# Kernel tuning notes

Hardware: AMD Instinct MI355X
Metric: run time of the kernel (lower is better)

The kernel has to match this reference:

```python
import jax, jax.numpy as jnp
from jax import lax

D_MODEL = 1024
BATCH = 32
SEQ = 256
DEPTH = 2
DEC_BATCH = 4
DEC_SEQ = 4096
PAST_LEN = 512

GRID_W = 64
D_FF = 4 * D_MODEL
EPS = 1e-6
D_RNN = D_MODEL // 2
RNN_BLOCKS = 8
RNN_BLOCK = D_RNN // RNN_BLOCKS
CONV_W = 4
LRU_C = 8.0
D_POOL = D_MODEL // 2
POOL_WINDOWS = (2, 4, 8, 16)
POOL_GROUP = D_POOL // len(POOL_WINDOWS)
N_HEADS = 16
QK_NOPE = 64
QK_ROPE = 32
V_HEAD = 64
Q_RANK = 384
KV_RANK = 256
ROPE_BASE = 10000.0
Q_BLOCK = 128


def rms_norm(x, g):
    xf = x.astype(jnp.float32)
    y = xf * lax.rsqrt(jnp.mean(xf * xf, axis=-1, keepdims=True) + EPS)
    return (y * g.astype(jnp.float32)).astype(x.dtype)


def adaln(cond, w_mod, b_mod):
    m = jax.nn.silu(cond) @ w_mod + b_mod
    return [t[:, None, :] for t in jnp.split(m, 6, axis=-1)]


def modulate(x, g, shift, scale):
    return rms_norm(x, g) * (1 + scale) + shift


def sq_relu_mlp(h, w1, w2):
    return jnp.square(jax.nn.relu(h @ w1)) @ w2


def dwconv_centred(x, w, b):
    S = x.shape[1]
    left = CONV_W // 2
    xp = jnp.pad(x, ((0, 0), (left, CONV_W - 1 - left), (0, 0)))
    return b + sum(xp[:, k:k + S] * w[k] for k in range(CONV_W))


def rglru_scan(xc, w_a, b_a, w_i, b_i, lam, h0, reverse):
    B, S, _ = xc.shape
    xf = xc.astype(jnp.float32)
    xb = xf.reshape(B, S, RNN_BLOCKS, RNN_BLOCK)
    r = jax.nn.sigmoid(jnp.einsum('bsni,nij->bsnj', xb, w_a).reshape(B, S, D_RNN) + b_a)
    i = jax.nn.sigmoid(jnp.einsum('bsni,nij->bsnj', xb, w_i).reshape(B, S, D_RNN) + b_i)
    log_a = LRU_C * r * jax.nn.log_sigmoid(lam.astype(jnp.float32))
    a = jnp.exp(log_a)
    u = jnp.sqrt(-jnp.expm1(2.0 * log_a)) * (i * xf)
    if reverse:
        a, u = jnp.flip(a, axis=1), jnp.flip(u, axis=1)
    u = u.at[:, 0].add(a[:, 0] * h0.astype(jnp.float32))

    def combine(lhs, rhs):
        a1, b1 = lhs
        a2, b2 = rhs
        return a1 * a2, a2 * b1 + b2

    _, h = lax.associative_scan(combine, (a, u), axis=1)
    h_last = h[:, -1]
    if reverse:
        h = jnp.flip(h, axis=1)
    return h, h_last


def multiscale_pool(xp, w_pool, s_pool):
    B, S, _ = xp.shape
    xf = xp.astype(jnp.float32)
    cs = jnp.pad(jnp.cumsum(xf, axis=1), ((0, 0), (1, 0), (0, 0)))
    t = jnp.arange(S)
    outs = []
    for gi, w in enumerate(POOL_WINDOWS):
        left = w // 2
        right = w - 1 - left
        lo = jnp.maximum(t - left, 0)
        hi = jnp.minimum(t + right, S - 1) + 1
        sl = slice(gi * POOL_GROUP, (gi + 1) * POOL_GROUP)
        csg = cs[..., sl]
        mean = (csg[:, hi] - csg[:, lo]) / (hi - lo).astype(jnp.float32)[None, :, None]
        outs.append(mean - xf[..., sl])
    d = jnp.stack(outs, axis=2)
    y = jnp.einsum('bsgc,gcd->bsgd', d, w_pool).reshape(B, S, D_POOL)
    return (y * s_pool).astype(xp.dtype)


def lru_pool_mixer(h, p, h0_fwd, h0_bwd):
    z = h @ p['w_in']
    xr, gate, xpool = jnp.split(z, [D_RNN, 2 * D_RNN], axis=-1)
    xc = dwconv_centred(xr, p['conv_w'], p['conv_b'])
    hf, hf_last = rglru_scan(xc, p['lru_w_a'][0], p['lru_b_a'][0], p['lru_w_i'][0], p['lru_b_i'][0],
                             p['lru_lam'][0], h0_fwd, False)
    hb, hb_last = rglru_scan(xc, p['lru_w_a'][1], p['lru_b_a'][1], p['lru_w_i'][1], p['lru_b_i'][1],
                             p['lru_lam'][1], h0_bwd, True)
    y_rnn = (hf + hb).astype(h.dtype) * jax.nn.gelu(gate)
    y_pool = multiscale_pool(xpool, p['pool_w'], p['pool_scale'])
    out = jnp.concatenate([y_rnn, y_pool], axis=-1) @ p['w_out']
    return out, jnp.stack([hf_last, hb_last], axis=1)


def axial_angles(S):
    rows = S // GRID_W
    row = jnp.broadcast_to(jnp.arange(rows)[:, None], (rows, GRID_W)).reshape(-1).astype(jnp.float32)
    col = jnp.broadcast_to(jnp.arange(GRID_W)[None, :], (rows, GRID_W)).reshape(-1).astype(jnp.float32)
    half = QK_ROPE // 2
    inv = ROPE_BASE ** (-jnp.arange(0, half, 2, dtype=jnp.float32) / half)
    return row[:, None] * inv, col[:, None] * inv


def rope_rotate(x, ang):
    x1, x2 = jnp.split(x, 2, axis=-1)
    cos, sin = jnp.cos(ang), jnp.sin(ang)
    return jnp.concatenate([x1 * cos - x2 * sin, x2 * cos + x1 * sin], axis=-1)


def rope2d(x, ang_r, ang_c):
    xf = x.astype(jnp.float32)
    half = QK_ROPE // 2
    return jnp.concatenate([rope_rotate(xf[..., :half], ang_r),
                            rope_rotate(xf[..., half:], ang_c)], axis=-1).astype(x.dtype)


def mla_project(h, p):
    B, S, _ = h.shape
    z = h @ p['w_in']
    cq, ckv, kpe = jnp.split(z, [Q_RANK, Q_RANK + KV_RANK], axis=-1)
    q = (rms_norm(cq, p['g_q']) @ p['w_qb']).reshape(B, S, N_HEADS, QK_NOPE + QK_ROPE)
    return q[..., :QK_NOPE], q[..., QK_NOPE:], rms_norm(ckv, p['g_kv']), kpe


def mla_expand(ckv, w_kvb):
    B, S, _ = ckv.shape
    kv = (ckv @ w_kvb).reshape(B, S, N_HEADS, QK_NOPE + V_HEAD)
    return kv[..., :QK_NOPE], kv[..., QK_NOPE:]


def attend_blocked(q_nope, q_pe, k_nope, k_pe, v):
    B, S, H, _ = q_nope.shape
    nb = S // Q_BLOCK
    scale = (QK_NOPE + QK_ROPE) ** -0.5

    def block(args):
        qn, qp = args
        s = (jnp.einsum('bqhd,bkhd->bhqk', qn, k_nope)
             + jnp.einsum('bqhr,bkr->bhqk', qp, k_pe)).astype(jnp.float32) * scale
        pr = jax.nn.softmax(s, axis=-1).astype(v.dtype)
        return jnp.einsum('bhqk,bkhd->bqhd', pr, v)

    def to_blocks(t):
        return jnp.moveaxis(t.reshape(B, nb, Q_BLOCK, *t.shape[2:]), 1, 0)

    o = lax.map(block, (to_blocks(q_nope), to_blocks(q_pe)))
    return jnp.moveaxis(o, 0, 1).reshape(B, S, H * V_HEAD)


def mla_context(h, p):
    q_nope, q_pe, ckv, kpe = mla_project(h, p)
    k_nope, v = mla_expand(ckv, p['w_kvb'])
    o = attend_blocked(q_nope, q_pe, k_nope, kpe, v)
    return o @ p['w_out'], ckv, kpe


def mla_latent(h, p, ctx_ckv, ctx_kpe):
    S = h.shape[1]
    q_nope, q_pe, ckv, kpe = mla_project(h, p)
    ang_r, ang_c = axial_angles(S)
    q_pe = rope2d(q_pe, ang_r[:, None, :], ang_c[:, None, :])
    kpe = rope2d(kpe, ang_r, ang_c)
    k_lat, v_lat = mla_expand(ckv, p['w_kvb'])
    k_ctx, v_ctx = mla_expand(ctx_ckv.astype(h.dtype), p['w_kvb'])
    k_nope = jnp.concatenate([k_lat, k_ctx], axis=1)
    k_pe = jnp.concatenate([kpe, ctx_kpe.astype(h.dtype)], axis=1)
    v = jnp.concatenate([v_lat, v_ctx], axis=1)
    o = attend_blocked(q_nope, q_pe, k_nope, k_pe, v)
    return o @ p['w_out']


def setup_inputs(seed: int = 0) -> dict:
    key = jax.random.key(seed)
    ks = iter(jax.random.split(key, 64))
    nrm = lambda shape, s: jax.random.normal(next(ks), shape, jnp.float32) * s
    gain = lambda n: 1.0 + nrm((n,), 0.02)
    D = D_MODEL
    a0 = jax.random.uniform(next(ks), (2, D_RNN), jnp.float32, 0.9, 0.999)
    pa = a0 ** (1.0 / LRU_C)
    lam = jnp.log(pa) - jnp.log1p(-pa)
    return {
        "x_prompt": nrm((BATCH, SEQ, D), 1.0),
        "x_sample": nrm((DEC_BATCH, DEC_SEQ, D), 1.0),
        "state_l0_lru": nrm((DEC_BATCH, 2, D_RNN), 1.0),
        "cache_l1_ckv": nrm((DEC_BATCH, PAST_LEN, KV_RANK), 1.0),
        "cache_l1_kpe": nrm((DEC_BATCH, PAST_LEN, QK_ROPE), 1.0),
        "c": nrm((DEC_BATCH, D), 1.0),
        "c_ctx": nrm((D,), 1.0),
        "l0_w_mod": nrm((D, 6 * D), D ** -0.5),
        "l0_b_mod": nrm((6 * D,), 0.02),
        "l0_g_mix": gain(D),
        "l0_g_ffn": gain(D),
        "l0_w_in": nrm((D, 2 * D_RNN + D_POOL), D ** -0.5),
        "l0_conv_w": nrm((CONV_W, D_RNN), CONV_W ** -0.5),
        "l0_conv_b": nrm((D_RNN,), 0.02),
        "l0_lru_w_a": nrm((2, RNN_BLOCKS, RNN_BLOCK, RNN_BLOCK), RNN_BLOCK ** -0.5),
        "l0_lru_b_a": nrm((2, D_RNN), 0.02),
        "l0_lru_w_i": nrm((2, RNN_BLOCKS, RNN_BLOCK, RNN_BLOCK), RNN_BLOCK ** -0.5),
        "l0_lru_b_i": nrm((2, D_RNN), 0.02),
        "l0_lru_lam": lam,
        "l0_pool_w": nrm((len(POOL_WINDOWS), POOL_GROUP, POOL_GROUP), POOL_GROUP ** -0.5),
        "l0_pool_scale": gain(D_POOL),
        "l0_w_out": nrm((D_RNN + D_POOL, D), (D_RNN + D_POOL) ** -0.5),
        "l0_ffn_w1": nrm((D, D_FF), D ** -0.5),
        "l0_ffn_w2": nrm((D_FF, D), D_FF ** -0.5),
        "l1_w_mod": nrm((D, 6 * D), D ** -0.5),
        "l1_b_mod": nrm((6 * D,), 0.02),
        "l1_g_mix": gain(D),
        "l1_g_ffn": gain(D),
        "l1_w_in": nrm((D, Q_RANK + KV_RANK + QK_ROPE), D ** -0.5),
        "l1_g_q": gain(Q_RANK),
        "l1_w_qb": nrm((Q_RANK, N_HEADS * (QK_NOPE + QK_ROPE)), Q_RANK ** -0.5),
        "l1_g_kv": gain(KV_RANK),
        "l1_w_kvb": nrm((KV_RANK, N_HEADS * (QK_NOPE + V_HEAD)), KV_RANK ** -0.5),
        "l1_w_out": nrm((N_HEADS * V_HEAD, D), (N_HEADS * V_HEAD) ** -0.5),
        "l1_ffn_w1": nrm((D, D_FF), D ** -0.5),
        "l1_ffn_w2": nrm((D_FF, D), D_FF ** -0.5),
        "g_final": gain(D),
    }


def reference(x_prompt, x_sample, state_l0_lru, cache_l1_ckv, cache_l1_kpe, c, c_ctx,
              l0_w_mod, l0_b_mod, l0_g_mix, l0_g_ffn, l0_w_in, l0_conv_w, l0_conv_b,
              l0_lru_w_a, l0_lru_b_a, l0_lru_w_i, l0_lru_b_i, l0_lru_lam, l0_pool_w, l0_pool_scale,
              l0_w_out, l0_ffn_w1, l0_ffn_w2,
              l1_w_mod, l1_b_mod, l1_g_mix, l1_g_ffn, l1_w_in, l1_g_q, l1_w_qb, l1_g_kv, l1_w_kvb,
              l1_w_out, l1_ffn_w1, l1_ffn_w2, g_final):
    layers = [
        dict(w_mod=l0_w_mod, b_mod=l0_b_mod, g_mix=l0_g_mix, g_ffn=l0_g_ffn, w_in=l0_w_in,
             conv_w=l0_conv_w, conv_b=l0_conv_b, lru_w_a=l0_lru_w_a, lru_b_a=l0_lru_b_a,
             lru_w_i=l0_lru_w_i, lru_b_i=l0_lru_b_i, lru_lam=l0_lru_lam, pool_w=l0_pool_w,
             pool_scale=l0_pool_scale, w_out=l0_w_out, ffn_w1=l0_ffn_w1, ffn_w2=l0_ffn_w2),
        dict(w_mod=l1_w_mod, b_mod=l1_b_mod, g_mix=l1_g_mix, g_ffn=l1_g_ffn, w_in=l1_w_in,
             g_q=l1_g_q, w_qb=l1_w_qb, g_kv=l1_g_kv, w_kvb=l1_w_kvb, w_out=l1_w_out,
             ffn_w1=l1_ffn_w1, ffn_w2=l1_ffn_w2),
    ]
    caches = [(state_l0_lru,), (cache_l1_ckv, cache_l1_kpe)]
    xp, xs = x_prompt, x_sample
    new_state = []
    for l in range(DEPTH):
        p = layers[l]
        mp = adaln(c_ctx[None, :], p['w_mod'], p['b_mod'])
        ms = adaln(c, p['w_mod'], p['b_mod'])
        hp = modulate(xp, p['g_mix'], mp[0], mp[1])
        hs = modulate(xs, p['g_mix'], ms[0], ms[1])
        if l % 2 == 0:
            zeros = jnp.zeros((xp.shape[0], D_RNN), jnp.float32)
            op, st = lru_pool_mixer(hp, p, zeros, zeros)
            st_in = caches[l][0]
# ... rest of the reference not shown
```

## Files before the change

### kernel.hip

```cpp
#include <hip/hip_runtime.h>
#include <hip/hip_cooperative_groups.h>
#include <cstdio>
#include <cstdint>
namespace cg = cooperative_groups;
#ifndef PROBE_PH
#define PROBE_PH -1
#endif

typedef unsigned short bf16_t;
typedef short bf16x8 __attribute__((ext_vector_type(8)));
typedef short s16x4 __attribute__((ext_vector_type(4)));
typedef float f32x4 __attribute__((ext_vector_type(4)));
typedef float f32x16 __attribute__((ext_vector_type(16)));
typedef unsigned u32x4 __attribute__((ext_vector_type(4)));
typedef unsigned u32x2 __attribute__((ext_vector_type(2)));

constexpr int DM = 1024, MP = 8192, MS = 16384, M = MP + MS, DFF = 4096;
constexpr int SEQ = 256, DSEQ = 4096, PAST = 512, NB_S = 4;
constexpr int KROWS = MP + NB_S * (DSEQ + PAST);
constexpr int SKEYS = DSEQ + PAST;
constexpr int MH = M / 2;
constexpr float EPS = 1e-6f;
constexpr int NPH = 24;

// ... 88 lines not shown
  if (threadIdx.x == 0) (void)xb_add(&bar[XB_XCNT(xb_xcc_id())], 1u);
  return b;
}
__device__ __forceinline__ void xcd_barrier_complete(unsigned* bar, unsigned x, unsigned& nloc, unsigned& nx) {
  const unsigned G = (unsigned)gdim_();
  unsigned sum, cnt, mine, sp = 0u;
  for (;;) {
    sum = 0u; cnt = 0u; mine = 0u;
#pragma unroll
    for (unsigned j = 0; j < 16; ++j) { const unsigned c = xb_ld(&bar[XB_XCNT(j)]); sum += c; cnt += (c > 0u) ? 1u : 0u; mine = (j == x) ? c : mine; }
    if (sum == G) break;
    __builtin_amdgcn_s_sleep(1);
    if ((++sp & 255u) == 0u) { if (xb_ld(&bar[XB_TMO])) break; if (sp > XB_SPIN_CAP) { atomicAdd(&bar[XB_TMO], 1u); break; } }
  }
  nloc = mine > 0u ? mine : 1u; nx = cnt > 0u ? cnt : 1u;
}
__device__ __forceinline__ void xcd_barrier(const XcdBarrier& b) {
  asm volatile("s_waitcnt vmcnt(0)" ::: "memory");
  __syncthreads();
  if (threadIdx.x == 0) {
    unsigned* bar = b.bar; unsigned bx = xb_xcc_id(); asm volatile("" : "+s"(bx));
    __builtin_amdgcn_s_waitcnt(0);
    unsigned nloc = b.st[0], nx = b.st[1];
    if (nloc == 0u) { xcd_barrier_complete(bar, bx, nloc, nx); b.st[0] = nloc; b.st[1] = nx; }
    const unsigned old = xb_add(&bar[XB_XSUB(bx)], 1u);
    const unsigned gen = old / nloc;
    if (old + 1u == (gen + 1u) * nloc) {
      __builtin_amdgcn_fence(__ATOMIC_RELEASE, "agent");
      asm volatile("s_waitcnt vmcnt(0)" ::: "memory");
      const unsigned og = xb_add(&bar[XB_TOP], 1u);
      const unsigned tg = og / nx;
      if (og + 1u == (tg + 1u) * nx) xb_add(&bar[XB_TOPGEN], 1u);
      else XB_SPIN(xb_ld(&bar[XB_TOPGEN]) == tg, bar);
      __builtin_amdgcn_fence(__ATOMIC_ACQUIRE, "agent");
      xb_add(&bar[XB_XGEN(bx)], 1u);
      asm volatile("s_waitcnt vmcnt(0)" ::: "memory");
    } else {
      XB_SPIN(xb_ld(&bar[XB_XGEN(bx)]) == gen, bar);
      __builtin_amdgcn_fence(__ATOMIC_ACQUIRE, "agent");
      asm volatile("s_waitcnt vmcnt(0)" ::: "memory");
    }
  }
  __syncthreads();
}

constexpr int BM = 256, BK = 64, HALF = 128, HT = HALF * BK, NXCD = 8, WGM = 8;
__device__ __forceinline__ int lds_byte(int r, int c) {
  int st = (r >> 4) * 2 + (c >> 5), rr = r & 15, cc = c & 31, ob = rr * 64 + cc * 2;
  return st * 1024 + (ob ^ (((ob >> 9) & 1) << 5));
}
__device__ __forceinline__ void stage_rc(int b, int& R, int& C) {
  int st = b / 1024, sb = b % 1024, swz = sb ^ (((sb >> 9) & 1) << 5);
  R = (st >> 1) * 16 + swz / 64; C = (st & 1) * 32 + (swz % 64) / 2;
}

struct GemmDesc {
  const bf16_t* A; const bf16_t* Bt; int lda, ldb, Mrows, N, K;
  int mode;
  void* out; int ldc;
  const float* src0; const float* src1; const float* gate; int row_off; int dry;
};

__device__ __forceinline__ void gemm_epi(const GemmDesc& g, int row, int col, f32x4 v) {
#if PROBE_PH >= 0
  if (g.dry) return;
#endif
  if (g.mode == 0) {
    u32x2 w; w.x = cvtpk(v[0], v[1]); w.y = cvtpk(v[2], v[3]);
    *(u32x2*)((bf16_t*)g.out + (size_t)row * g.ldc + col) = w;
  } else if (g.mode == 1) {
    float a = fmaxf(v[0], 0.f), b = fmaxf(v[1], 0.f), c = fmaxf(v[2], 0.f), d = fmaxf(v[3], 0.f);
    u32x2 w; w.x = cvtpk(a * a, b * b); w.y = cvtpk(c * c, d * d);
    *(u32x2*)((bf16_t*)g.out + (size_t)row * g.ldc + col) = w;
  } else if (g.mode == 2) {
    int rg = row + g.row_off;
    const float* sp = rg < MP ? g.src0 + (size_t)rg * DM + col : g.src1 + (size_t)(rg - MP) * DM + col;
    f32x4 x = *(const f32x4*)sp;
    f32x4 gt = *(const f32x4*)(g.gate + cond_of_row(rg) * 6144 + col);
    *(f32x4*)((float*)g.out + (size_t)rg * DM + col) = x + gt * v;
  } else {
    *(f32x4*)((float*)g.out + (size_t)row * g.ldc + col) = v;
  }
}

template <int MF>
__device__ __forceinline__ void gemm_tile(const GemmDesc& g, int brow, int bcol) {
  constexpr int AH = MF * 32;
  bf16_t* shm = (bf16_t*)dyn_shm;
  const bf16_t* A = g.A; const bf16_t* Bt = g.Bt; const int lda = g.lda, ldb = g.ldb, K = g.K;
#define SA(b,h) (shm+((b)*2+(h))*HT)
#define SB(b,h) (shm+(4+(b)*2+(h))*HT)
#define STAGE(P,BASE,LD,VO,br,kt) do{const unsigned char* _ub=(const unsigned char*)(BASE)+((size_t)(br)*(LD)+(size_t)(kt)*BK)*2; \
    unsigned _vo=VO; asm volatile("":"+v"(_vo)); \
    __builtin_amdgcn_global_load_lds((const unsigned*)(_ub+_vo), (__attribute__((address_space(3))) unsigned*)((unsigned char*)(P)+tid*16),16,0,0); \
    __builtin_amdgcn_global_load_lds((const unsigned*)(_ub+(size_t)(LD)*128+_vo), (__attribute__((address_space(3))) unsigned*)((unsigned char*)(P)+tid*16+8192),16,0,0);}while(0)
#define LDA(dst,b,h) for(int m=0;m<MF;++m)for(int k=0;k<2;++k) \
    dst[m][k]=*reinterpret_cast<const bf16x8*>((char*)SA(b,h)+lds_byte(wr*(MF*16)+m*16+fr,k*32+fq*8))
#define LDB(dst,b,h) for(int n=0;n<2;++n)for(int k=0;k<2;++k) \
    dst[n][k]=*reinterpret_cast<const bf16x8*>((char*)SB(b,h)+lds_byte(wc*32+n*16+fr,k*32+fq*8))
#define MMA(ai,bj,At,Bt_) do{__builtin_amdgcn_s_setprio(1); \
    for(int m=0;m<MF;++m)for(int n=0;n<2;++n)for(int k=0;k<2;++k) \
      acc[ai][bj][m][n]=__builtin_amdgcn_mfma_f32_16x16x32_bf16(Bt_[n][k],At[m][k],acc[ai][bj][m][n],0,0,0); \
    __builtin_amdgcn_s_setprio(0);}while(0)
#define WAIT_V(n) asm volatile("s_waitcnt vmcnt(" #n ")":::"memory")
#define WAIT_L(n) asm volatile("s_waitcnt lgkmcnt(" #n ")":::"memory")
#define BAR __builtin_amdgcn_s_barrier()
#define SCHED __builtin_amdgcn_sched_barrier(0)
  const int tid = tid_();
  const int wid = __builtin_amdgcn_readfirstlane(tid >> 6), lane = tid & 63, wr = wid >> 2, wc = wid & 3, fr = lane & 15, fq = lane >> 4;
  unsigned voA, voB;
  { int r_, c_; stage_rc(tid * 16, r_, c_); voA = (unsigned)(r_ * lda + c_) * 2u; voB = (unsigned)(r_ * ldb + c_) * 2u; }
  f32x4 acc[2][2][MF][2] = {};
  bf16x8 At[MF][2], B0[2][2], B1[2][2];
  const int nt = K / BK;
  __syncthreads();
  STAGE(SB(0,0),Bt,ldb,voB,bcol,0); STAGE(SA(0,0),A,lda,voA,brow,0);
  STAGE(SB(0,1),Bt,ldb,voB,bcol+HALF,0); STAGE(SA(0,1),A,lda,voA,brow+AH,0);
  if(wr==1)BAR;
  WAIT_V(4); BAR;
  STAGE(SB(1,0),Bt,ldb,voB,bcol,1); STAGE(SA(1,0),A,lda,voA,brow,1); STAGE(SB(1,1),Bt,ldb,voB,bcol+HALF,1);
  WAIT_V(6); BAR;
  for(int t=0;t<nt-2;t+=2){
    LDB(B0,0,0); SCHED; LDA(At,0,0); STAGE(SA(1,1),A,lda,voA,brow+AH,t+1);
    if (MF == 4) WAIT_L(8); else WAIT_L(6); BAR; WAIT_L(0); MMA(0,0,At,B0); BAR; SCHED;
    LDB(B1,0,1); STAGE(SB(0,0),Bt,ldb,voB,bcol,t+2);
    BAR; WAIT_L(0); MMA(0,1,At,B1); BAR;
    LDA(At,0,1); STAGE(SA(0,0),A,lda,voA,brow,t+2);
    BAR; WAIT_L(0); MMA(1,0,At,B0); BAR; SCHED;
    STAGE(SB(0,1),Bt,ldb,voB,bcol+HALF,t+2);
    WAIT_V(6); BAR; MMA(1,1,At,B1); BAR;
    LDB(B0,1,0); SCHED; LDA(At,1,0); STAGE(SA(0,1),A,lda,voA,brow+AH,t+2);
    if (MF == 4) WAIT_L(8); else WAIT_L(6); BAR; WAIT_L(0); MMA(0,0,At,B0); BAR; SCHED;
    LDB(B1,1,1); STAGE(SB(1,0),Bt,ldb,voB,bcol,t+3);
    BAR; WAIT_L(0); MMA(0,1,At,B1); BAR;
    LDA(At,1,1); STAGE(SA(1,0),A,lda,voA,brow,t+3);
    BAR; WAIT_L(0); MMA(1,0,At,B0); BAR; SCHED;
    STAGE(SB(1,1),Bt,ldb,voB,bcol+HALF,t+3);
    WAIT_V(6); BAR; MMA(1,1,At,B1); BAR;
  }
  { LDB(B0,0,0); LDA(At,0,0); STAGE(SA(1,1),A,lda,voA,brow+AH,nt-1);
    BAR; WAIT_L(0); MMA(0,0,At,B0); BAR;
    LDB(B1,0,1); BAR; WAIT_L(0); MMA(0,1,At,B1); BAR;
    LDA(At,0,1); WAIT_V(4); BAR; WAIT_L(0); MMA(1,0,At,B0); MMA(1,1,At,B1); BAR; }
  { LDB(B0,1,0); LDA(At,1,0); WAIT_V(2); BAR; WAIT_L(0); MMA(0,0,At,B0); BAR;
    LDB(B1,1,1); WAIT_V(0); BAR; WAIT_L(0); MMA(0,1,At,B1); BAR;
    LDA(At,1,1); BAR; WAIT_L(0); MMA(1,0,At,B0); MMA(1,1,At,B1); BAR; }
  if(wr==0)BAR;
  const int tid2 = tid_(); const int wid2 = tid2 >> 6, lane2 = tid2 & 63;
  if (g.mode <= 1) {
    unsigned char* st = dyn_shm;
    const int lrow = (wid2 >> 2) * (MF * 16) + (lane2 & 15), lcol = (wid2 & 3) * 32 + (lane2 >> 4) * 4;
    const bool sq = g.mode == 1;
#pragma unroll
    for(int ai=0;ai<2;++ai)
#pragma unroll
      for(int m=0;m<MF;++m)
#pragma unroll
        for(int bj=0;bj<2;++bj)
#pragma unroll
          for(int n=0;n<2;++n) {
            f32x4 v = acc[ai][bj][m][n];
            if (sq) { v[0] = fmaxf(v[0], 0.f); v[1] = fmaxf(v[1], 0.f); v[2] = fmaxf(v[2], 0.f); v[3] = fmaxf(v[3], 0.f); v = v * v; }
            u32x2 w; w.x = cvtpk(v[0], v[1]); w.y = cvtpk(v[2], v[3]);
            *(u32x2*)(st + (lrow + ai * AH + m * 16) * 544 + (lcol + bj * HALF + n * 16) * 2) = w;
          }
    __syncthreads();
#if PROBE_PH >= 0
    if (!g.dry)
#endif
    {
      bf16_t* ob = (bf16_t*)g.out + (size_t)brow * g.ldc + bcol;
      const int r0 = wid2 * (MF * 8) + (lane2 >> 5), c16 = (lane2 & 31);
#pragma unroll 4
      for (int i = 0; i < MF * 4; ++i) {
        const int r = r0 + 2 * i;
        u32x4 w = *(const u32x4*)(st + r * 544 + c16 * 16);
        *(u32x4*)(ob + (size_t)r * g.ldc + c16 * 8) = w;
      }
    }
  } else {
  const int erow = brow + (wid2 >> 2) * (MF * 16) + (lane2 & 15), ecol = bcol + (wid2 & 3) * 32 + (lane2 >> 4) * 4;
#pragma unroll
  for(int ai=0;ai<2;++ai)
#pragma unroll
    for(int m=0;m<MF;++m)
#pragma unroll
      for(int bj=0;bj<2;++bj)
#pragma unroll
        for(int n=0;n<2;++n)
          gemm_epi(g, erow+ai*AH+m*16, ecol+bj*HALF+n*16, acc[ai][bj][m][n]);
  }
#undef SA
#undef SB
#undef STAGE
#undef LDA
#undef LDB
#undef MMA
}

__device__ __forceinline__ void tile_of(int L, int nM, int nN, int nwg, int th, int& brow, int& bcol) {
  int wgid = L;
  { const int q = nwg / NXCD, r = nwg % NXCD, xcd = wgid % NXCD, off = wgid / NXCD; wgid = (xcd < r ? xcd * (q + 1) : r * (q + 1) + (xcd - r) * q) + off; }
  const int nig = WGM * nN, gid = wgid / nig, fm = gid * WGM, gsz = (nM - fm) < WGM ? (nM - fm) : WGM;
  brow = (fm + ((wgid % nig) % gsz)) * th; bcol = ((wgid % nig) / gsz) * BM;
}
__device__ __forceinline__ void gemm_phase(const GemmDesc& g) {
  const int G = gdim_();
  const bool m3 = (g.Mrows % 192) == 0 && g.N <= 1536;
  const int th = m3 ? 192 : 256;
  const int nM = g.Mrows / th, nN = g.N / BM, nwg = nM * nN;
  for (int L = bid_(); L < nwg; L += G) {
    int brow, bcol; tile_of(L, nM, nN, nwg, th, brow, bcol);
    if (m3) gemm_tile<3>(g, brow, bcol); else gemm_tile<4>(g, brow, bcol);
  }
}

constexpr float ATT_SCALE = 0.10206207261596577f;
constexpr float ATT_THR = 8.f;
constexpr int SHM_V = 64 * 64 * 2, SHM_K = 64 * 128 * 2;
#define KSWZ(row, colB) ((row) * 256 + ((colB) ^ (((row) & 7) << 4)))
#define SBAR() __builtin_amdgcn_sched_barrier(0)
__device__ __forceinline__ int crow(int r, int hi) { return (r & 3) + 8 * (r >> 2) + 4 * hi; }

__device__ __forceinline__ void partialSM(f32x16& p0, f32x16& p1, float& m_reg, float& alpha, bool first) {
  constexpr float THRL = ATT_THR * 1.4426950408889634f;
  float pmax = p0[0];
#pragma unroll
  for (int r = 1; r < 16; ++r) pmax = fmaxf(pmax, p0[r]);
#pragma unroll
  for (int r = 0; r < 16; ++r) pmax = fmaxf(pmax, p1[r]);
  { auto rr = __builtin_amdgcn_permlane32_swap(__float_as_uint(pmax), __float_as_uint(pmax), false, false);
    pmax = fmaxf(__uint_as_float(rr[0]), __uint_as_float(rr[1])); }
  if (first) {
    alpha = 0.f; m_reg = pmax;
#pragma unroll
    for (int r = 0; r < 16; ++r) p0[r] -= pmax;
#pragma unroll
    for (int r = 0; r < 16; ++r) p1[r] -= pmax;
  } else if (__builtin_expect(__all(pmax <= THRL), 1)) { alpha = 1.f; }
  else { const float d = fmaxf(pmax, 0.f); alpha = __builtin_amdgcn_exp2f(-d); m_reg += d;
#pragma unroll
    for (int r = 0; r < 16; ++r) p0[r] -= d;
#pragma unroll
    for (int r = 0; r < 16; ++r) p1[r] -= d;
  }
#pragma unroll
  for (int r = 0; r < 16; ++r) p0[r] = __builtin_amdgcn_exp2f(p0[r]);
}
__device__ __forceinline__ void finishSM(f32x16& p0, f32x16& p1, float alpha, float& l_reg, bf16x8& pa0, bf16x8& pa1, bf16x8& pa2, bf16x8& pa3) {
#pragma unroll
  for (int r = 0; r < 16; ++r) p1[r] = __builtin_amdgcn_exp2f(p1[r]);
  float ps = 0;
#pragma unroll
  for (int r = 0; r < 16; ++r) ps += p0[r];
#pragma unroll
  for (int r = 0; r < 16; ++r) ps += p1[r];
  { auto rr = __builtin_amdgcn_permlane32_swap(__float_as_uint(ps), __float_as_uint(ps), false, false);
    ps = __uint_as_float(rr[0]) + __uint_as_float(rr[1]); }
  l_reg = l_reg * alpha + ps;
#define PK4(P, BASE, OUT) do { unsigned a0 = cvtpk(P[BASE + 0], P[BASE + 1]), a1 = cvtpk(P[BASE + 2], P[BASE + 3]);   \
    unsigned b0 = cvtpk(P[BASE + 4], P[BASE + 5]), b1 = cvtpk(P[BASE + 6], P[BASE + 7]);                              \
    auto r0 = __builtin_amdgcn_permlane32_swap(a0, b0, false, false); auto r1 = __builtin_amdgcn_permlane32_swap(a1, b1, false, false); \
    u32x4 w = {r0[0], r1[0], r0[1], r1[1]}; OUT = *reinterpret_cast<bf16x8*>(&w); } while (0)
  PK4(p0, 0, pa0); PK4(p0, 8, pa1); PK4(p1, 0, pa2); PK4(p1, 8, pa3);
#undef PK4
}
__device__ __forceinline__ void qkt(f32x16& p0, f32x16& p1, const unsigned char* Ks, const bf16x8* qr, int r32, int hi, float init) {
#pragma unroll
  for (int r = 0; r < 16; ++r) { p0[r] = init; p1[r] = init; }
#pragma unroll
  for (int d0 = 0; d0 < 6; ++d0) { int cb = (d0 * 16 + hi * 8) * 2;
    bf16x8 b0 = *reinterpret_cast<const bf16x8*>(Ks + KSWZ(r32, cb));
    bf16x8 b1 = *reinterpret_cast<const bf16x8*>(Ks + KSWZ(32 + r32, cb));
    p0 = __builtin_amdgcn_mfma_f32_32x32x16_bf16(b0, qr[d0], p0, 0, 0, 0);
    p1 = __builtin_amdgcn_mfma_f32_32x32x16_bf16(b1, qr[d0], p1, 0, 0, 0); }
}
__device__ __forceinline__ int v_st(int k, int c) { const int kk = (k & ~0xC) | ((k & 4) << 1) | ((k & 8) >> 1); return ((kk >> 3) * 2 + (c >> 5)) * 512 + ((kk & 7) * 32 + (c & 31)) * 2; }
__device__ __forceinline__ int v_rd_base(int lane) { return ((lane & 3) << 3) | (((lane >> 2) & 3) << 6) | (((lane >> 4) & 1) << 5) | (((lane >> 5) & 1) << 8); }
constexpr int v_rd_off(int d0, int ks, int half) { return d0 * 512 + ks * 2048 + half * 1024; }
template <int OFF> __device__ __forceinline__ s16x4 tr_read(int vb) {
  s16x4 r; asm volatile("ds_read_b64_tr_b16 %0, %1 offset:%2" : "=&v"(r) : "v"(vb), "i"(OFF) : "memory"); return r;
}
__device__ __forceinline__ void pv_d0(f32x16* o, int vb, bf16x8 pa0, bf16x8 pa1, bf16x8 pa2, bf16x8 pa3) {
  const s16x4 l0 = tr_read<v_rd_off(0, 0, 0)>(vb), h0 = tr_read<v_rd_off(0, 0, 1)>(vb), l1 = tr_read<v_rd_off(0, 1, 0)>(vb), h1 = tr_read<v_rd_off(0, 1, 1)>(vb);
  const s16x4 l2 = tr_read<v_rd_off(0, 2, 0)>(vb), h2 = tr_read<v_rd_off(0, 2, 1)>(vb), l3 = tr_read<v_rd_off(0, 3, 0)>(vb), h3 = tr_read<v_rd_off(0, 3, 1)>(vb);
  const s16x4 m0 = tr_read<v_rd_off(1, 0, 0)>(vb), n0 = tr_read<v_rd_off(1, 0, 1)>(vb), m1 = tr_read<v_rd_off(1, 1, 0)>(vb), n1 = tr_read<v_rd_off(1, 1, 1)>(vb);
  const s16x4 m2 = tr_read<v_rd_off(1, 2, 0)>(vb), n2 = tr_read<v_rd_off(1, 2, 1)>(vb), m3 = tr_read<v_rd_off(1, 3, 0)>(vb), n3 = tr_read<v_rd_off(1, 3, 1)>(vb);
  asm volatile("s_waitcnt lgkmcnt(0)" ::: "memory"); SBAR();
#define PK(L, H) (bf16x8){L[0], L[1], L[2], L[3], H[0], H[1], H[2], H[3]}
  o[0] = __builtin_amdgcn_mfma_f32_32x32x16_bf16(pa0, PK(l0, h0), o[0], 0, 0, 0);
  o[1] = __builtin_amdgcn_mfma_f32_32x32x16_bf16(pa0, PK(m0, n0), o[1], 0, 0, 0);
  o[0] = __builtin_amdgcn_mfma_f32_32x32x16_bf16(pa1, PK(l1, h1), o[0], 0, 0, 0);
  o[1] = __builtin_amdgcn_mfma_f32_32x32x16_bf16(pa1, PK(m1, n1), o[1], 0, 0, 0);
  o[0] = __builtin_amdgcn_mfma_f32_32x32x16_bf16(pa2, PK(l2, h2), o[0], 0, 0, 0);
  o[1] = __builtin_amdgcn_mfma_f32_32x32x16_bf16(pa2, PK(m2, n2), o[1], 0, 0, 0);
  o[0] = __builtin_amdgcn_mfma_f32_32x32x16_bf16(pa3, PK(l3, h3), o[0], 0, 0, 0);
  o[1] = __builtin_amdgcn_mfma_f32_32x32x16_bf16(pa3, PK(m3, n3), o[1], 0, 0, 0);
#undef PK
}

__device__ __forceinline__ void attn_unit(bf16_t* Qrows, int h, const bf16_t* KVb, const bf16_t* KPb, int nkeys, bool rope, int s0, const float* ropetab, int dry) {
  unsigned char* lds = dyn_shm;
  const int tid = tid_(), wid = tid >> 6, lane = tid & 63, r32 = lane & 31, hi = lane >> 5;
  unsigned char* V_lds = lds; unsigned char* K_lds = lds + 2 * SHM_V;
  float* ws = (float*)(lds + 2 * SHM_V + 2 * SHM_K) + wid * 64; float* li_l = ws; float* al_l = ws + 32;
  float m_reg = -1e30f, l_reg = 0; f32x16 o[2] = {}; bf16x8 qr[6];
  __syncthreads();
  {
    const int row = wid * 32 + r32;
    const bf16_t* Qn = Qrows + (size_t)row * 1536 + h * 64 + hi * 8;
#pragma unroll
    for (int d0 = 0; d0 < 4; ++d0) qr[d0] = *reinterpret_cast<const bf16x8*>(Qn + d0 * 16);
    const bf16_t* Qp = Qrows + (size_t)row * 1536 + 1024 + h * 32;
    const int s = s0 + row;
#pragma unroll
    for (int blk = 0; blk < 2; ++blk) {
      bf16x8 x1 = *reinterpret_cast<const bf16x8*>(Qp + blk * 16), x2 = *reinterpret_cast<const bf16x8*>(Qp + blk * 16 + 8);
      if (rope) {
        const int pos = blk == 0 ? (s >> 6) : (s & 63);
        const float* tb = ropetab + pos * 16;
        float ov[8];
#pragma unroll
        for (int j = 0; j < 8; ++j) {
          float a = bf2f((bf16_t)x1[j]), b = bf2f((bf16_t)x2[j]), cs = tb[2 * j], sn = tb[2 * j + 1];
          ov[j] = hi == 0 ? a * cs - b * sn : b * cs + a * sn;
        }
        u32x4 w = {cvtpk(ov[0], ov[1]), cvtpk(ov[2], ov[3]), cvtpk(ov[4], ov[5]), cvtpk(ov[6], ov[7])};
        qr[4 + blk] = *reinterpret_cast<bf16x8*>(&w);
      } else {
        qr[4 + blk] = hi == 0 ? x1 : x2;
      }
    }
  }
  const int vrow = tid >> 3, vc = (tid & 7) * 8, vst = v_st(vrow, vc);
  const bf16_t* vsrc = KVb + (size_t)vrow * 2048 + h * 128 + 64 + vc;
  const bool kact = tid < 384;
  const int kr = kact ? tid / 12 : 0, kc = kact ? (tid % 12) * 8 : 0;
  const bf16_t* ksrc = kc < 64 ? KVb + (size_t)kr * 2048 + h * 128 + kc : KPb + (size_t)kr * 32 + (kc - 64);
  const long kstride = kc < 64 ? 2048 : 32;
  const int kst0 = KSWZ(kr, kc * 2), kst1 = KSWZ(32 + kr, kc * 2);
  const int vb0 = (int)(uintptr_t)V_lds + v_rd_base(lane);
  struct { bf16x8 vs, ks0, ks1; } sr_[2];
#define SLOAD(i, k0) do { sr_[i].vs = *reinterpret_cast<const bf16x8*>(vsrc + (size_t)(k0) * 2048); \
    if (kact) { sr_[i].ks0 = *reinterpret_cast<const bf16x8*>(ksrc + (long)(k0) * kstride); sr_[i].ks1 = *reinterpret_cast<const bf16x8*>(ksrc + (long)((k0) + 32) * kstride); } } while (0)
#define SWRITE(b, i) do { *(bf16x8*)(V_lds + (b) * SHM_V + vst) = sr_[i].vs; \
    if (kact) { *(bf16x8*)(K_lds + (b) * SHM_K + kst0) = sr_[i].ks0; *(bf16x8*)(K_lds + (b) * SHM_K + kst1) = sr_[i].ks1; } } while (0)
#define RESC(a) do { if (__any((a) < 1.f)) { if (hi == 0) al_l[r32] = (a); asm volatile("s_waitcnt lgkmcnt(0)" ::: "memory"); \
    for (int d = 0; d < 2; ++d) for (int r = 0; r < 16; ++r) o[d][r] *= al_l[crow(r, hi)]; } } while (0)
  f32x16 pA0, pA1, pB0, pB1; float alA, alB; bf16x8 pa0, pa1, pa2, pa3; const int NT = nkeys / 64;
  constexpr int SE = 0, SO = 1;
  SLOAD(SE, 0); SWRITE(0, SE); __syncthreads();
  qkt(pA0, pA1, K_lds, qr, r32, hi, 0.f); partialSM(pA0, pA1, m_reg, alA, true);
  SLOAD(SO, 64); if (2 < NT) SLOAD(SE, 128);
  SWRITE(1, SO); __syncthreads();
  for (int j = 1; j + 1 < NT; j += 2) {
    SBAR(); qkt(pB0, pB1, K_lds + SHM_K, qr, r32, hi, -m_reg);
    finishSM(pA0, pA1, alA, l_reg, pa0, pa1, pa2, pa3); SBAR();
    SLOAD(SO, (j + 2) * 64); SBAR();
    pv_d0(o, vb0, pa0, pa1, pa2, pa3); partialSM(pB0, pB1, m_reg, alB, false);
    __syncthreads(); SWRITE(0, SE);
    RESC(alB); __syncthreads();
    SBAR(); qkt(pA0, pA1, K_lds, qr, r32, hi, -m_reg);
    finishSM(pB0, pB1, alB, l_reg, pa0, pa1, pa2, pa3); SBAR();
    if (j + 3 < NT) SLOAD(SE, (j + 3) * 64); SBAR();
    pv_d0(o, vb0 + SHM_V, pa0, pa1, pa2, pa3); partialSM(pA0, pA1, m_reg, alA, false);
    __syncthreads(); SWRITE(1, SO);
    RESC(alA); __syncthreads();
  }
  SBAR(); qkt(pB0, pB1, K_lds + SHM_K, qr, r32, hi, -m_reg);
  finishSM(pA0, pA1, alA, l_reg, pa0, pa1, pa2, pa3); SBAR();
  pv_d0(o, vb0, pa0, pa1, pa2, pa3); partialSM(pB0, pB1, m_reg, alB, false);
  __syncthreads(); RESC(alB);
  finishSM(pB0, pB1, alB, l_reg, pa0, pa1, pa2, pa3); SBAR();
  pv_d0(o, vb0 + SHM_V, pa0, pa1, pa2, pa3);
  if (hi == 0) li_l[r32] = l_reg; asm volatile("s_waitcnt lgkmcnt(0)" ::: "memory");
  float rli[16];
#pragma unroll
  for (int r = 0; r < 16; ++r) rli[r] = __builtin_amdgcn_rcpf(li_l[crow(r, hi)]);
  bf16_t* Ow = Qrows + (size_t)(wid * 32) * 1536 + h * 64;
  if (!dry)
#pragma unroll
  for (int r = 0; r < 16; ++r) { int orow = crow(r, hi);
#pragma unroll
    for (int d0 = 0; d0 < 2; ++d0) Ow[(size_t)orow * 1536 + d0 * 32 + r32] = f2bf(o[d0][r] * rli[r]); }
#undef SLOAD
#undef SWRITE
#undef RESC
}

__device__ __forceinline__ void attn_phase(KP p, int dry) {
  bf16_t* Q = (bf16_t*)(p->ws + WS_Q); const bf16_t* KV = (const bf16_t*)(p->ws + WS_KV); const bf16_t* KP = (const bf16_t*)(p->ws + WS_KPE);
  const float* ropetab = (const float*)(p->ws + WS_ROPE);
  const int xcd = bid_() & 7, slot = bid_() >> 3;
  const int G = gdim_();
  const int nit = G == 256 ? 6 : (1536 + G - 1) / G;
  for (int i = 0; i < nit; ++i) {
    int u;
    if (G == 256) u = i < 4 ? ((i * 16 + xcd * 2 + (slot >> 4)) << 4) + (slot & 15) : 1024 + (i - 4) * 256 + xcd * 32 + slot;
    else { u = bid_() + i * G; if (u >= 1536) break; }
    const bool samp = u < 1024;
    const int pair = samp ? u >> 4 : u - 1024, qb = samp ? u & 15 : 0, b = pair >> 4, h = pair & 15;
    const size_t qrow = samp ? (size_t)(MP + b * DSEQ + qb * 256) : (size_t)(b * SEQ);
    const size_t krow = samp ? (size_t)(MP + b * SKEYS) : (size_t)(b * SEQ);
    attn_unit(Q + qrow * 1536, h, KV + krow * 2048, KP + krow * 32, samp ? SKEYS : SEQ, samp, qb * 256, ropetab, dry);
  }
}

__device__ void mod_gemv_item(KP p, int it) {
  float* lds = (float*)dyn_shm;
  const int l = it / 96, n0 = (it % 96) * 64, tid = tid_();
  const float* wmod = p->in[l == 0 ? 7 : 24]; const float* bmod = p->in[l == 0 ? 8 : 25];
  __syncthreads();
  for (int e = tid; e < 5 * 1024; e += 512) { int c = e >> 10, k = e & 1023; float v = c == 0 ? p->in[6][k] : p->in[5][(c - 1) * 1024 + k]; lds[e] = v / (1.f + __expf(-v)); }
  __syncthreads();
  const int col = tid & 63, ks = tid >> 6;
  float a0 = 0, a1 = 0, a2 = 0, a3 = 0, a4 = 0;
  const float* wp = wmod + (size_t)(ks * 128) * 6144 + n0 + col;
#pragma unroll 8
  for (int k = 0; k < 128; ++k) { float w = wp[(size_t)k * 6144]; int kk = ks * 128 + k;
    a0 += lds[kk] * w; a1 += lds[1024 + kk] * w; a2 += lds[2048 + kk] * w; a3 += lds[3072 + kk] * w; a4 += lds[4096 + kk] * w; }
  float* red = lds + 5 * 1024;
  red[(ks * 5 + 0) * 64 + col] = a0; red[(ks * 5 + 1) * 64 + col] = a1; red[(ks * 5 + 2) * 64 + col] = a2; red[(ks * 5 + 3) * 64 + col] = a3; red[(ks * 5 + 4) * 64 + col] = a4;
  __syncthreads();
  if (tid < 320) { int c = tid >> 6, cc = tid & 63; float s = 0;
#pragma unroll
    for (int k8 = 0; k8 < 8; ++k8) s += red[(k8 * 5 + c) * 64 + cc];
    ((float*)(p->ws + WS_MOD))[(l * 5 + c) * 6144 + n0 + cc] = s + bmod[n0 + cc]; }
}

struct CvtMat { const float* src; int K, N, Npad; bf16_t* dst; int ldk, perm; };
__device__ __forceinline__ CvtMat get_mat(KP p, int layer, int i) {
  bf16_t* WB = (bf16_t*)(p->ws + WS_WB);
  if (layer == 0) {
    switch (i) {
      case 0: return CvtMat{p->in[11], 1024, 1536, 1536, WB + W0_IN, 1024, 0};
      case 1: return CvtMat{p->in[21], 1024, 1024, 1024, WB + W0_OUT, 1024, 0};
      case 2: return CvtMat{p->in[22], 1024, 4096, 4096, WB + W0_W1, 1024, 0};
      default: return CvtMat{p->in[23], 4096, 1024, 1024, WB + W0_W2, 4096, 0};
    }
  } else {
    switch (i) {
      case 0: return CvtMat{p->in[28], 1024, 672, 768, WB + W1_IN, 1024, 0};
      case 1: return CvtMat{p->in[30], 384, 1536, 1536, WB + W1_QB, 384, 1};
      case 2: return CvtMat{p->in[32], 256, 2048, 2048, WB + W1_KVB, 256, 0};
      case 3: return CvtMat{p->in[33], 1024, 1024, 1024, WB + W1_OUT, 1024, 0};
      case 4: return CvtMat{p->in[34], 1024, 4096, 4096, WB + W1_W1, 1024, 0};
      default: return CvtMat{p->in[35], 4096, 1024, 1024, WB + W1_W2, 4096, 0};
    }
  }
}
struct CvtTile { const float* src; int K, N; bf16_t* dst; int ldk, perm, k0, n0; };
__device__ __forceinline__ CvtTile cvt_desc(KP p, int layer, int t, int total) {
  bf16_t* WB = (bf16_t*)(p->ws + WS_WB);
  const int nm = layer == 0 ? 4 : 6;
  if (t < total) {
    int tt = t, i = 0;
    for (; i < nm - 1; ++i) { CvtMat m = get_mat(p, layer, i); int c = (m.K / 64) * (m.Npad / 64); if (tt < c) break; tt -= c; }
    const CvtMat m = get_mat(p, layer, i);
    const int nn = m.Npad / 64;
    return CvtTile{m.src, m.K, m.N, m.dst, m.ldk, m.perm, (tt / nn) * 64, (tt % nn) * 64};
  }
  const int e = t - total;
  if (e < 32) {
    const int dg = e >> 3, nb = e & 7, dir = dg >> 1, gate = dg & 1;
    return CvtTile{p->in[gate == 0 ? 14 : 16] + (size_t)(dir * 8 + nb) * 4096, 64, 64, WB + W0_G + (size_t)e * 4096, 64, 0, 0, 0};
  }
  const int e2 = e - 32, gi = e2 >> 2, q = e2 & 3;
  return CvtTile{p->in[19] + (size_t)gi * 16384, 128, 128, WB + W0_P + (size_t)gi * 16384, 128, 0, (q >> 1) * 64, (q & 1) * 64};
}
__device__ __forceinline__ void cvt_load(const CvtTile& d, int tid, f32x4& v0, f32x4& v1) {
  const int kk = tid >> 4, n4 = (tid & 15) * 4;
  const f32x4 zero = {0.f, 0.f, 0.f, 0.f};
  const bool ok = d.n0 + n4 < d.N;
  const float* sp = d.src + (size_t)(d.k0 + kk) * d.N + d.n0 + (ok ? n4 : 0);
  v0 = ok ? *(const f32x4*)sp : zero;
  v1 = ok ? *(const f32x4*)(sp + (size_t)32 * d.N) : zero;
}
__device__ void cvt_weights(KP p, int layer, int start, int stride) {
  float* tile = (float*)dyn_shm;
  const int total = layer == 0 ? 384 + 256 + 1024 + 1024 : 192 + 144 + 128 + 256 + 1024 + 1024;
  const int all = total + (layer == 0 ? 32 + 16 : 0);
  const int tid = tid_();
  int t = start;
  if (t >= all) return;
  CvtTile d = cvt_desc(p, layer, t, total);
  f32x4 v0, v1; cvt_load(d, tid, v0, v1);
  for (;;) {
    const int kk = tid >> 4, n4 = (tid & 15) * 4;
    __syncthreads();
    tile[kk * 65 + n4 + 0] = v0[0]; tile[kk * 65 + n4 + 1] = v0[1]; tile[kk * 65 + n4 + 2] = v0[2]; tile[kk * 65 + n4 + 3] = v0[3];
    tile[(kk + 32) * 65 + n4 + 0] = v1[0]; tile[(kk + 32) * 65 + n4 + 1] = v1[1]; tile[(kk + 32) * 65 + n4 + 2] = v1[2]; tile[(kk + 32) * 65 + n4 + 3] = v1[3];
    __syncthreads();
    const int tn = t + stride; const bool more = tn < all;
    CvtTile dn = d;
    if (more) { dn = cvt_desc(p, layer, tn, total); cvt_load(dn, tid, v0, v1); }
    {
      int n = tid >> 3, k8 = (tid & 7) * 8, ng = d.n0 + n;
      if (d.perm) { int hh = ng / 96, dd = ng % 96; ng = dd < 64 ? hh * 64 + dd : 1024 + hh * 32 + (dd - 64); }
      float v[8];
#pragma unroll
      for (int j = 0; j < 8; ++j) v[j] = tile[(k8 + j) * 65 + n];
      const float wsc = d.perm ? ATT_SCALE * 1.4426950408889634f : 1.f;
      u32x4 w = {cvtpk(v[0] * wsc, v[1] * wsc), cvtpk(v[2] * wsc, v[3] * wsc), cvtpk(v[4] * wsc, v[5] * wsc), cvtpk(v[6] * wsc, v[7] * wsc)};
      *(u32x4*)(d.dst + (size_t)ng * d.ldk + d.k0 + k8) = w;
    }
    if (!more) break;
    t = tn; d = dn;
  }
}

__device__ __forceinline__ void mod_row_store(bf16_t* H, int row, int lane, const f32x4 (&x)[4], const f32x4 (&gv)[4], float ss, const float* modl, int chunk_shift) {
  const float rstd = rsqrtf(ss * (1.f / DM) + EPS);
  const float* mc = modl + cond_of_row(row) * 6144 + chunk_shift * 1024;
#pragma unroll
  for (int i = 0; i < 4; ++i) {
    const int col = (i * 64 + lane) * 4;
    f32x4 sh = *(const f32x4*)(mc + col), sc = *(const f32x4*)(mc + 1024 + col);
    f32x4 y = x[i] * rstd * gv[i] * (sc + 1.f) + sh;
    u32x2 w; w.x = cvtpk(y[0], y[1]); w.y = cvtpk(y[2], y[3]);
    *(u32x2*)(H + (size_t)row * DM + col) = w;
  }
}
__device__ void modulate_phase(KP p, const float* src0, const float* src1, const float* g, const float* modl, int chunk_shift) {
  bf16_t* H = (bf16_t*)(p->ws + WS_H);
  const int tid = tid_(); const int wid = tid >> 6, lane = tid & 63;
  f32x4 gv[4];
#pragma unroll
  for (int i = 0; i < 4; ++i) gv[i] = *(const f32x4*)(g + (i * 64 + lane) * 4);
  const int stride = gdim_() * 8;
  for (int row = bid_() * 8 + wid; row < M; row += 2 * stride) {
    const int row2 = row + stride; const bool v2 = row2 < M; const int r2 = v2 ? row2 : row;
    const float* xp = row < MP ? src0 + (size_t)row * DM : src1 + (size_t)(row - MP) * DM;
    const float* xq = r2 < MP ? src0 + (size_t)r2 * DM : src1 + (size_t)(r2 - MP) * DM;
    f32x4 x[4], z[4]; float ss = 0, s2 = 0;
#pragma unroll
    for (int i = 0; i < 4; ++i) { x[i] = *(const f32x4*)(xp + (i * 64 + lane) * 4); z[i] = *(const f32x4*)(xq + (i * 64 + lane) * 4); }
#pragma unroll
    for (int i = 0; i < 4; ++i) { ss += x[i][0] * x[i][0] + x[i][1] * x[i][1] + x[i][2] * x[i][2] + x[i][3] * x[i][3]; s2 += z[i][0] * z[i][0] + z[i][1] * z[i][1] + z[i][2] * z[i][2] + z[i][3] * z[i][3]; }
    ss = wave_sum(ss, lane); s2 = wave_sum(s2, lane);
    mod_row_store(H, row, lane, x, gv, ss, modl, chunk_shift);
    if (v2) mod_row_store(H, row2, lane, z, gv, s2, modl, chunk_shift);
  }
}
__device__ void final_norm_phase(KP p, int dry) {
  float* X = p->out; const float* g = p->in[36];
  const int tid = tid_(); const int wid = tid >> 6, lane = tid & 63;
  f32x4 gv[4];
#pragma unroll
  for (int i = 0; i < 4; ++i) gv[i] = *(const f32x4*)(g + (i * 64 + lane) * 4);
  const int stride = gdim_() * 8;
  for (int row = bid_() * 8 + wid; row < M; row += 2 * stride) {
    const int row2 = row + stride; const bool v2 = row2 < M; const int r2 = v2 ? row2 : row;
    float* xp = X + (size_t)row * DM; float* xq = X + (size_t)r2 * DM;
    f32x4 x[4], z[4]; float ss = 0, s2 = 0;
#pragma unroll
    for (int i = 0; i < 4; ++i) { x[i] = *(const f32x4*)(xp + (i * 64 + lane) * 4); z[i] = *(const f32x4*)(xq + (i * 64 + lane) * 4); }
#pragma unroll
    for (int i = 0; i < 4; ++i) { ss += x[i][0] * x[i][0] + x[i][1] * x[i][1] + x[i][2] * x[i][2] + x[i][3] * x[i][3]; s2 += z[i][0] * z[i][0] + z[i][1] * z[i][1] + z[i][2] * z[i][2] + z[i][3] * z[i][3]; }
    ss = wave_sum(ss, lane); s2 = wave_sum(s2, lane);
    const float rstd = rsqrtf(ss * (1.f / DM) + EPS), rstd2 = rsqrtf(s2 * (1.f / DM) + EPS);
    if (!dry) {
#pragma unroll
      for (int i = 0; i < 4; ++i) *(f32x4*)(xp + (i * 64 + lane) * 4) = x[i] * rstd * gv[i];
      if (v2) {
#pragma unroll
        for (int i = 0; i < 4; ++i) *(f32x4*)(xq + (i * 64 + lane) * 4) = z[i] * rstd2 * gv[i];
      }
    }
  }
}
struct L1Row { f32x4 qa, qb, kv; float kp; };
__device__ __forceinline__ void l1_row_load(const float* Z1, int row, int lane, L1Row& r) {
  const float* z = Z1 + (size_t)row * 768;
  const f32x4 zero = {0.f, 0.f, 0.f, 0.f};
  r.qa = lane < 48 ? *(const f32x4*)(z + lane * 4) : zero;
  r.qb = lane < 48 ? *(const f32x4*)(z + 192 + lane * 4) : zero;
  r.kv = *(const f32x4*)(z + 384 + lane * 4);
  r.kp = lane < 32 ? z[640 + lane] : 0.f;
}
__device__ __forceinline__ void l1_row_finish(KP p, int row, int lane, const L1Row& r, const f32x4& gqa, const f32x4& gqb, const f32x4& gk) {
  bf16_t* CQN = (bf16_t*)(p->ws + WS_CQN); bf16_t* CKVN = (bf16_t*)(p->ws + WS_CKVN); bf16_t* KPE = (bf16_t*)(p->ws + WS_KPE);
  const float* ropetab = (const float*)(p->ws + WS_ROPE);
  float ss = r.qa[0] * r.qa[0] + r.qa[1] * r.qa[1] + r.qa[2] * r.qa[2] + r.qa[3] * r.qa[3] + r.qb[0] * r.qb[0] + r.qb[1] * r.qb[1] + r.qb[2] * r.qb[2] + r.qb[3] * r.qb[3];
  ss = wave_sum(ss, lane);
  const float rstd = rsqrtf(ss * (1.f / 384) + EPS);
  if (lane < 48) {
    const f32x4 ya = r.qa * rstd * gqa, yb = r.qb * rstd * gqb;
    u32x2 wa; wa.x = cvtpk(ya[0], ya[1]); wa.y = cvtpk(ya[2], ya[3]);
    u32x2 wb; wb.x = cvtpk(yb[0], yb[1]); wb.y = cvtpk(yb[2], yb[3]);
    *(u32x2*)(CQN + (size_t)row * 384 + lane * 4) = wa; *(u32x2*)(CQN + (size_t)row * 384 + 192 + lane * 4) = wb;
  }
  const float s2 = wave_sum(r.kv[0] * r.kv[0] + r.kv[1] * r.kv[1] + r.kv[2] * r.kv[2] + r.kv[3] * r.kv[3], lane);
  const float r2 = rsqrtf(s2 * (1.f / 256) + EPS);
  const f32x4 y = r.kv * r2 * gk;
  int krow; bool rope; int s = 0;
  if (row < MP) { krow = row; rope = false; *(f32x4*)(p->out + O_CKV + (size_t)row * 256 + lane * 4) = y; }
  else { int b = (row - MP) >> 12; s = (row - MP) & 4095; krow = MP + b * SKEYS + s; rope = true; }
  u32x2 w; w.x = cvtpk(y[0], y[1]); w.y = cvtpk(y[2], y[3]);
  *(u32x2*)(CKVN + (size_t)krow * 256 + lane * 4) = w;
  const float kp = r.kp;
  const float partner = lane_xor(kp, lane, 8);
  if (!rope) { if (lane < 32) { p->out[O_KPE + (size_t)row * 32 + lane] = kp; KPE[(size_t)krow * 32 + lane] = f2bf(kp); } }
  else if (lane < 32) {
    int pos = lane < 16 ? (s >> 6) : (s & 63); int j = lane & 7;
    float cs = ropetab[pos * 16 + 2 * j], sn = ropetab[pos * 16 + 2 * j + 1];
    float ov = (lane & 8) == 0 ? kp * cs - partner * sn : kp * cs + partner * sn;
    KPE[(size_t)krow * 32 + lane] = f2bf(ov);
  }
}
__device__ void l1_rows_phase(KP p) {
  const float* Z1 = (const float*)(p->ws + WS_Z1);
  bf16_t* CKVN = (bf16_t*)(p->ws + WS_CKVN); bf16_t* KPE = (bf16_t*)(p->ws + WS_KPE);
  const int tid = tid_(); const int wid = tid >> 6, lane = tid & 63;
  const int l48 = lane < 48 ? lane : 0;
  const f32x4 gqa = *(const f32x4*)(p->in[29] + l48 * 4), gqb = *(const f32x4*)(p->in[29] + 192 + l48 * 4), gk = *(const f32x4*)(p->in[31] + lane * 4);
  const int stride = gdim_() * 8;
  for (int row = bid_() * 8 + wid; row < M; row += 2 * stride) {
    const int row2 = row + stride; const bool v2 = row2 < M;
    L1Row ra, rb;
    l1_row_load(Z1, row, lane, ra); l1_row_load(Z1, v2 ? row2 : row, lane, rb);
    l1_row_finish(p, row, lane, ra, gqa, gqb, gk);
    if (v2) l1_row_finish(p, row2, lane, rb, gqa, gqb, gk);
  }
  for (int idx = bid_() * 8 + wid; idx < NB_S * PAST; idx += stride) {
    const int b = idx >> 9, j = idx & 511, krow = MP + b * SKEYS + DSEQ + j;
    f32x4 kv = *(const f32x4*)(p->in[3] + ((size_t)(b * PAST + j)) * 256 + lane * 4);
    u32x2 w; w.x = cvtpk(kv[0], kv[1]); w.y = cvtpk(kv[2], kv[3]);
    *(u32x2*)(CKVN + (size_t)krow * 256 + lane * 4) = w;
    if (lane < 32) KPE[(size_t)krow * 32 + lane] = f2bf(p->in[4][((size_t)(b * PAST + j)) * 32 + lane]);
  }
}

__device__ __forceinline__ float fast_sigmoid(float x) { return __builtin_amdgcn_rcpf(1.f + __expf(-x)); }
__device__ __forceinline__ float fast_gelu(float x) {
  float u = 0.7978845608028654f * (x + 0.044715f * x * x * x);
  float e = __expf(2.f * u);
  float th = 1.f - 2.f * __builtin_amdgcn_rcpf(e + 1.f);
  return 0.5f * x * (1.f + th);
}
__device__ __forceinline__ float bperm(int srclane, float v) { return __int_as_float(__builtin_amdgcn_ds_bpermute(srclane << 2, __float_as_int(v))); }
__device__ __forceinline__ void scan4(float& P, float& H, int lane, int stepl, int oq) {
  { const float Pp = bperm(lane - stepl, P), Hp = bperm(lane - stepl, H); if (oq >= 1) { H = P * Hp + H; P = Pp * P; } }
  { const float Pp = bperm(lane - 2 * stepl, P), Hp = bperm(lane - 2 * stepl, H); if (oq >= 2) { H = P * Hp + H; P = Pp * P; } }
}
__device__ void lru_item(KP p, int cidx, int nb, int mode) {
  const bf16_t* Z0 = (const bf16_t*)(p->ws + WS_Z0); bf16_t* H = (bf16_t*)(p->ws + WS_H);
  const bf16_t* Wg = (const bf16_t*)(p->ws + WS_WB) + W0_G;
  const float* LS8 = (const float*)(p->ws + WS_LS8);
  float2* SUM = (float2*)(p->ws + WS_SUM);
  float* xrL = (float*)dyn_shm;
  float* xc = xrL + 67 * 64;
  bf16_t* xcb = (bf16_t*)(xc + 64 * 64);
  float* Hs = (float*)(xcb + 64 * 72);
  const int tid = tid_(), lane = tid & 63, fr = lane & 15, fq = lane >> 4;
  const int wid = __builtin_amdgcn_readfirstlane(tid >> 6), dir = wid >> 2, wq = wid & 3;
  const int t0 = cidx * 64;
  int s0, s1, bsamp = -1;
  if (t0 < MP) { s0 = (t0 / SEQ) * SEQ; s1 = s0 + SEQ; } else { bsamp = (t0 - MP) / DSEQ; s0 = MP + bsamp * DSEQ; s1 = s0 + DSEQ; }
  const int c0 = s0 / 64, c1 = s1 / 64;
  const int chc = tid & 63, cgc = nb * 64 + chc;
  const int ch = wq * 16 + fr, cg_ = nb * 64 + ch;
  const int oq = dir ? 3 - fq : fq, stepl = dir ? -16 : 16, lastl = fr + (dir ? 0 : 48);
  unsigned xv[5];
#pragma unroll
  for (int i = 0; i < 5; ++i) { int e = tid + i * 512; int r = e >> 5, c2 = (e & 31) * 2, t = t0 - 2 + r;
    xv[i] = (e < 67 * 32 && t >= s0 && t < s1) ? *(const unsigned*)(Z0 + (size_t)t * 1536 + nb * 64 + c2) : 0u; }
  const float* cw = p->in[12];
  const float w0 = cw[cgc], w1 = cw[512 + cgc], w2 = cw[1024 + cgc], w3 = cw[1536 + cgc], bb = p->in[13][cgc];
  const float ba = p->in[15][dir * 512 + cg_], bi = p->in[17][dir * 512 + cg_], l8 = LS8[dir * 512 + cg_];
  bf16x8 wa[2], wi[2];
  { const bf16_t* pa = Wg + (size_t)((dir * 2 + 0) * 8 + nb) * 4096 + (size_t)ch * 64 + fq * 8; const bf16_t* pi = pa + 8 * 4096;
    wa[0] = *(const bf16x8*)pa; wa[1] = *(const bf16x8*)(pa + 32); wi[0] = *(const bf16x8*)pi; wi[1] = *(const bf16x8*)(pi + 32); }
  unsigned gz[4] = {0u, 0u, 0u, 0u};
  if (mode == 1) {
#pragma unroll
    for (int i = 0; i < 4; ++i) { int e = tid + i * 512; int t = e >> 5, c2 = (e & 31) * 2; gz[i] = *(const unsigned*)(Z0 + (size_t)(t0 + t) * 1536 + 512 + nb * 64 + c2); }
  }
// ... 256 lines not shown
```

Baseline: 2.259 ms.

## Triple-buffer K/V tiles in MLA attention to halve block barriers

Moves the attention inner loop from double- to triple-buffered LDS tiles for K and V with a rotating buffer index. The write of the next tile can then go into a buffer nobody is reading, so each half-iteration needs one __syncthreads instead of two. The cost is 50% more LDS for the K/V staging, which may lower occupancy if LDS is the limit, and the buffer rotation logic adds some risk.

```diff
diff --git a/kernel.hip b/kernel.hip
--- a/kernel.hip
+++ b/kernel.hip
@@ -414,8 +414,8 @@
 __device__ __forceinline__ void attn_unit(bf16_t* Qrows, int h, const bf16_t* KVb, const bf16_t* KPb, int nkeys, bool rope, int s0, const float* ropetab, int dry) {
   unsigned char* lds = dyn_shm;
   const int tid = tid_(), wid = tid >> 6, lane = tid & 63, r32 = lane & 31, hi = lane >> 5;
-  unsigned char* V_lds = lds; unsigned char* K_lds = lds + 2 * SHM_V;
-  float* ws = (float*)(lds + 2 * SHM_V + 2 * SHM_K) + wid * 64; float* li_l = ws; float* al_l = ws + 32;
+  unsigned char* V_lds = lds; unsigned char* K_lds = lds + 3 * SHM_V;
+  float* ws = (float*)(lds + 3 * SHM_V + 3 * SHM_K) + wid * 64; float* li_l = ws; float* al_l = ws + 32;
   float m_reg = -1e30f, l_reg = 0; f32x16 o[2] = {}; bf16x8 qr[6];
   __syncthreads();
   {
@@ -461,30 +461,36 @@
     for (int d = 0; d < 2; ++d) for (int r = 0; r < 16; ++r) o[d][r] *= al_l[crow(r, hi)]; } } while (0)
   f32x16 pA0, pA1, pB0, pB1; float alA, alB; bf16x8 pa0, pa1, pa2, pa3; const int NT = nkeys / 64;
   constexpr int SE = 0, SO = 1;
-  SLOAD(SE, 0); SWRITE(0, SE); __syncthreads();
+  SLOAD(SE, 0); SWRITE(0, SE); SLOAD(SO, 64); __syncthreads();
   qkt(pA0, pA1, K_lds, qr, r32, hi, 0.f); partialSM(pA0, pA1, m_reg, alA, true);
-  SLOAD(SO, 64); if (2 < NT) SLOAD(SE, 128);
-  SWRITE(1, SO); __syncthreads();
+  SWRITE(1, SO); if (2 < NT) SLOAD(SE, 128);
+  int bc = 1;
   for (int j = 1; j + 1 < NT; j += 2) {
-    SBAR(); qkt(pB0, pB1, K_lds + SHM_K, qr, r32, hi, -m_reg);
+    const int bp = bc == 0 ? 2 : bc - 1, bn = bc == 2 ? 0 : bc + 1;
+    __syncthreads();
+    SBAR(); qkt(pB0, pB1, K_lds + bc * SHM_K, qr, r32, hi, -m_reg);
     finishSM(pA0, pA1, alA, l_reg, pa0, pa1, pa2, pa3); SBAR();
     SLOAD(SO, (j + 2) * 64); SBAR();
-    pv_d0(o, vb0, pa0, pa1, pa2, pa3); partialSM(pB0, pB1, m_reg, alB, false);
-    __syncthreads(); SWRITE(0, SE);
-    RESC(alB); __syncthreads();
-    SBAR(); qkt(pA0, pA1, K_lds, qr, r32, hi, -m_reg);
+    pv_d0(o, vb0 + bp * SHM_V, pa0, pa1, pa2, pa3); partialSM(pB0, pB1, m_reg, alB, false);
+    SWRITE(bn, SE);
+    RESC(alB);
+    __syncthreads();
+    SBAR(); qkt(pA0, pA1, K_lds + bn * SHM_K, qr, r32, hi, -m_reg);
     finishSM(pB0, pB1, alB, l_reg, pa0, pa1, pa2, pa3); SBAR();
     if (j + 3 < NT) SLOAD(SE, (j + 3) * 64); SBAR();
-    pv_d0(o, vb0 + SHM_V, pa0, pa1, pa2, pa3); partialSM(pA0, pA1, m_reg, alA, false);
-    __syncthreads(); SWRITE(1, SO);
-    RESC(alA); __syncthreads();
-  }
-  SBAR(); qkt(pB0, pB1, K_lds + SHM_K, qr, r32, hi, -m_reg);
-  finishSM(pA0, pA1, alA, l_reg, pa0, pa1, pa2, pa3); SBAR();
-  pv_d0(o, vb0, pa0, pa1, pa2, pa3); partialSM(pB0, pB1, m_reg, alB, false);
-  __syncthreads(); RESC(alB);
-  finishSM(pB0, pB1, alB, l_reg, pa0, pa1, pa2, pa3); SBAR();
-  pv_d0(o, vb0 + SHM_V, pa0, pa1, pa2, pa3);
+    pv_d0(o, vb0 + bc * SHM_V, pa0, pa1, pa2, pa3); partialSM(pA0, pA1, m_reg, alA, false);
+    SWRITE(bp, SO);
+    RESC(alA);
+    bc = bp;
+  }
+  { const int bp = bc == 0 ? 2 : bc - 1;
+    __syncthreads();
+    SBAR(); qkt(pB0, pB1, K_lds + bc * SHM_K, qr, r32, hi, -m_reg);
+    finishSM(pA0, pA1, alA, l_reg, pa0, pa1, pa2, pa3); SBAR();
+    pv_d0(o, vb0 + bp * SHM_V, pa0, pa1, pa2, pa3); partialSM(pB0, pB1, m_reg, alB, false);
+    RESC(alB);
+    finishSM(pB0, pB1, alB, l_reg, pa0, pa1, pa2, pa3); SBAR();
+    pv_d0(o, vb0 + bc * SHM_V, pa0, pa1, pa2, pa3); }
   if (hi == 0) li_l[r32] = l_reg; asm volatile("s_waitcnt lgkmcnt(0)" ::: "memory");
   float rli[16];
 #pragma unroll
```

After: 2.257 ms. Within noise of the previous version (-0.1%).
